# Kernel optimization log

Measured on AMD Instinct MI355X. Metric: run time of the kernel, lower is better.

## Reference

```python
import math
import jax, jax.numpy as jnp
from jax import lax

D_MODEL = 1024
BATCH = 16
SEQ = 2048
DEPTH = 4

GRID_W = 64
CTX_LEN = 256
N_MIXERS = 4
KIND_POOL = 0
KIND_CONV = 1
KIND_MLA = 2
KIND_DIFF = 3
ATTN_KINDS = (KIND_MLA, KIND_DIFF)
Q_BLOCK = 128
ROPE_BASE = 10000.0
NORM_EPS = 1e-6
D_FF = 4 * D_MODEL
POOL_WINDOWS = (2, 4, 8, 16)
POOL_GROUP = D_MODEL // len(POOL_WINDOWS)
CONV_WIDTH = 3
MLA_HEADS = D_MODEL // 128
MLA_NOPE = 128
MLA_ROPE = 64
MLA_V = 128
MLA_Q_LORA = 3 * D_MODEL // 8
MLA_KV_LORA = D_MODEL // 4
MLA_SCALE = (MLA_NOPE + MLA_ROPE) ** -0.5
DIFF_HEADS = D_MODEL // 128
DIFF_HEAD_DIM = D_MODEL // (2 * DIFF_HEADS)
DIFF_SCALE = DIFF_HEAD_DIM ** -0.5


def rms_norm(x, g):
    xf = x.astype(jnp.float32)
    y = xf * lax.rsqrt(jnp.mean(xf * xf, axis=-1, keepdims=True) + NORM_EPS)
    return (y * g.astype(jnp.float32)).astype(x.dtype)


def modulate(h, shift, scale):
    return h * (1.0 + scale) + shift


def axial_rope_tables(rows, rot_dim):
    t = jnp.arange(rows * GRID_W)
    row = (t // GRID_W).astype(jnp.float32)
    col = (t % GRID_W).astype(jnp.float32)
    n = rot_dim // 2
    inv_freq = ROPE_BASE ** (-jnp.arange(0, n, 2, dtype=jnp.float32) / n)

    def table(pos):
        ang = pos[:, None] * inv_freq[None, :]
        ang = jnp.concatenate([ang, ang], axis=-1)
        return (jnp.cos(ang), jnp.sin(ang))

    return table(row) + table(col)


def _rotate(x, cos, sin):
    half = x.shape[-1] // 2
    x1, x2 = x[..., :half], x[..., half:]
    return x * cos + jnp.concatenate([-x2, x1], axis=-1) * sin


def apply_axial_rope(x, rope):
    cos_r, sin_r, cos_c, sin_c = rope
    extra = x.ndim - 3

    def bc(t):
        return t.reshape((1, t.shape[0]) + (1,) * extra + (t.shape[1],))

    n = x.shape[-1] // 2
    xf = x.astype(jnp.float32)
    out = jnp.concatenate([_rotate(xf[..., :n], bc(cos_r), bc(sin_r)),
                           _rotate(xf[..., n:], bc(cos_c), bc(sin_c))], axis=-1)
    return out.astype(x.dtype)


def sweep_query_blocks(fn, *qs):
    b, length = qs[0].shape[:2]
    nb = length // Q_BLOCK
    blocks = tuple(jnp.moveaxis(q.reshape((b, nb, Q_BLOCK) + q.shape[2:]), 1, 0) for q in qs)
    out = lax.map(lambda blk: fn(*blk), blocks)
    return jnp.moveaxis(out, 0, 1).reshape((b, length) + out.shape[3:])


def pool_mixer(h, w_grp, scale):
    b, length, _ = h.shape
    hf = h.astype(jnp.float32)
    cs = jnp.concatenate([jnp.zeros_like(hf[:, :1]), jnp.cumsum(hf, axis=1)], axis=1)
    t = jnp.arange(length)
    parts = []
    for g, w in enumerate(POOL_WINDOWS):
        lo = w // 2
        hi = w - 1 - lo
        start = jnp.clip(t - lo, 0, length)
        end = jnp.clip(t + hi + 1, 0, length)
        sl = slice(g * POOL_GROUP, (g + 1) * POOL_GROUP)
        csg = cs[..., sl]
        win_sum = jnp.take(csg, end, axis=1) - jnp.take(csg, start, axis=1)
        count = (end - start).astype(jnp.float32)[None, :, None]
        parts.append(win_sum / count - hf[..., sl])
    d = jnp.stack(parts, axis=2).astype(h.dtype)
    y = jnp.einsum('blgc,gcd->blgd', d, w_grp).reshape(b, length, D_MODEL)
    return y * scale


def short_conv_mixer(h, w_in, conv_w, w_out):
    length = h.shape[1]
    b_gate, c_gate, v = jnp.split(h @ w_in, 3, axis=-1)
    u = c_gate * v
    pad = CONV_WIDTH // 2
    up = jnp.pad(u, ((0, 0), (pad, pad), (0, 0)))
    z = up[:, 0:length] * conv_w[0]
    for k in range(1, CONV_WIDTH):
        z = z + up[:, k:k + length] * conv_w[k]
    return (b_gate * z) @ w_out


def mla_mixer(h, hc, w_down, g_q, g_kv, w_uq, w_ukv, w_o, rope, need_ctx):
    def parse_q(a_q, rot):
        cq = rms_norm(a_q, g_q)
        q = (cq @ w_uq).reshape(a_q.shape[:2] + (MLA_HEADS, MLA_NOPE + MLA_ROPE))
        qn, qr = q[..., :MLA_NOPE], q[..., MLA_NOPE:]
        if rot is not None:
            qr = apply_axial_rope(qr, rot)
        return qn, qr

    def parse_kv(a_kv, rot):
        ckv = rms_norm(a_kv[..., :MLA_KV_LORA], g_kv)
        kr = a_kv[..., MLA_KV_LORA:]
        if rot is not None:
            kr = apply_axial_rope(kr, rot)
        kv = (ckv @ w_ukv).reshape(a_kv.shape[:2] + (MLA_HEADS, MLA_NOPE + MLA_V))
        return kv[..., :MLA_NOPE], kr, kv[..., MLA_NOPE:]

    def attend(qn, qr, kn, kr, v):
        def blk(qn_b, qr_b):
            s = (jnp.einsum('bqhd,bkhd->bhqk', qn_b, kn, preferred_element_type=jnp.float32)
                 + jnp.einsum('bqhr,bkr->bhqk', qr_b, kr, preferred_element_type=jnp.float32)) * MLA_SCALE
            p = jax.nn.softmax(s, axis=-1).astype(v.dtype)
            return jnp.einsum('bhqk,bkhd->bqhd', p, v)
        o = sweep_query_blocks(blk, qn, qr)
        return o.reshape(o.shape[:2] + (MLA_HEADS * MLA_V,)) @ w_o

    a = h @ w_down
    qn, qr = parse_q(a[..., :MLA_Q_LORA], rope)
    kn, kr, v = parse_kv(a[..., MLA_Q_LORA:], rope)
    if need_ctx:
        ac = hc @ w_down
        qn_c, qr_c = parse_q(ac[..., :MLA_Q_LORA], None)
        kn_c, kr_c, v_c = parse_kv(ac[..., MLA_Q_LORA:], None)
    else:
        kn_c, kr_c, v_c = parse_kv(hc @ w_down[:, MLA_Q_LORA:], None)
    y = attend(qn, qr, jnp.concatenate([kn, kn_c], axis=1), jnp.concatenate([kr, kr_c], axis=1),
               jnp.concatenate([v, v_c], axis=1))
    yc = attend(qn_c, qr_c, kn_c, kr_c, v_c) if need_ctx else None
    return y, yc


def diff_mixer(h, hc, w_qkv, lam_vecs, g_subln, w_o, lam_init, rope, need_ctx):
    lv = lam_vecs.astype(jnp.float32)
    lam = jnp.exp(jnp.sum(lv[0] * lv[1])) - jnp.exp(jnp.sum(lv[2] * lv[3])) + lam_init

    def heads_qk(t):
        return t.reshape(t.shape[:2] + (DIFF_HEADS, 2, DIFF_HEAD_DIM))

    def heads_v(t):
        return t.reshape(t.shape[:2] + (DIFF_HEADS, 2 * DIFF_HEAD_DIM))

    def attend(q, k, v):
        def blk(q_b):
            s = jnp.einsum('bqhjd,bkhjd->bhjqk', q_b, k, preferred_element_type=jnp.float32) * DIFF_SCALE
            p = jax.nn.softmax(s, axis=-1)
            a = p[:, :, 0] - lam * p[:, :, 1]
            return jnp.einsum('bhqk,bkhd->bqhd', a.astype(v.dtype), v)
        o = sweep_query_blocks(blk, q)
        o = rms_norm(o, g_subln) * (1.0 - lam_init)
        return o.reshape(o.shape[:2] + (D_MODEL,)) @ w_o

    q, k, v = jnp.split(h @ w_qkv, 3, axis=-1)
    q = apply_axial_rope(heads_qk(q), rope)
    k = apply_axial_rope(heads_qk(k), rope)
    v = heads_v(v)
    if need_ctx:
        qc, kc, vc = jnp.split(hc @ w_qkv, 3, axis=-1)
        qc = heads_qk(qc)
    else:
        kc, vc = jnp.split(hc @ w_qkv[:, D_MODEL:], 2, axis=-1)
    kc, vc = heads_qk(kc), heads_v(vc)
    y = attend(q, jnp.concatenate([k, kc], axis=1), jnp.concatenate([v, vc], axis=1))
    yc = attend(qc, kc, vc) if need_ctx else None
    return y, yc


def sqrelu_mlp(h, w1, w2):
    return jnp.square(jax.nn.relu(h @ w1)) @ w2


def setup_inputs(seed: int = 0) -> dict:
    key = jax.random.key(seed)
    k = jax.random.split(key, 24)

    def nrm(i, shape, scale):
        return jax.random.normal(k[i], shape, jnp.float32) * scale

    n_pool = len(range(KIND_POOL, DEPTH, N_MIXERS))
    n_conv = len(range(KIND_CONV, DEPTH, N_MIXERS))
    n_mla = len(range(KIND_MLA, DEPTH, N_MIXERS))
    n_diff = len(range(KIND_DIFF, DEPTH, N_MIXERS))
    D = D_MODEL
    return dict(
        x=nrm(0, (BATCH, SEQ, D), 1.0),
        c=nrm(1, (BATCH, D), 1.0),
        ctx=nrm(2, (BATCH, CTX_LEN, D), 1.0),
        c_ctx=nrm(3, (D,), 1.0),
        ada_w=nrm(4, (DEPTH, D, 6 * D), 0.5 * D ** -0.5),
        ada_b=nrm(5, (DEPTH, 6 * D), 0.02),
        norm_g=1.0 + nrm(6, (DEPTH, 4, D), 0.05),
        ffn_w1=nrm(7, (DEPTH, D, D_FF), D ** -0.5),
        ffn_w2=nrm(8, (DEPTH, D_FF, D), D_FF ** -0.5),
        pool_w=nrm(9, (n_pool, len(POOL_WINDOWS), POOL_GROUP, POOL_GROUP), POOL_GROUP ** -0.5),
        pool_scale=1.0 + nrm(10, (n_pool, D), 0.1),
        conv_in_w=nrm(11, (n_conv, D, 3 * D), D ** -0.5),
        conv_w=nrm(12, (n_conv, CONV_WIDTH, D), CONV_WIDTH ** -0.5),
        conv_out_w=nrm(13, (n_conv, D, D), D ** -0.5),
        mla_w_down=nrm(14, (n_mla, D, MLA_Q_LORA + MLA_KV_LORA + MLA_ROPE), D ** -0.5),
        mla_g_q=1.0 + nrm(15, (n_mla, MLA_Q_LORA), 0.05),
        mla_g_kv=1.0 + nrm(16, (n_mla, MLA_KV_LORA), 0.05),
        mla_w_uq=nrm(17, (n_mla, MLA_Q_LORA, MLA_HEADS * (MLA_NOPE + MLA_ROPE)), MLA_Q_LORA ** -0.5),
        mla_w_ukv=nrm(18, (n_mla, MLA_KV_LORA, MLA_HEADS * (MLA_NOPE + MLA_V)), MLA_KV_LORA ** -0.5),
        mla_w_o=nrm(19, (n_mla, MLA_HEADS * MLA_V, D), (MLA_HEADS * MLA_V) ** -0.5),
        diff_w_qkv=nrm(20, (n_diff, D, 3 * D), D ** -0.5),
        diff_lambda=nrm(21, (n_diff, 4, DIFF_HEAD_DIM), 0.1),
        diff_g_subln=1.0 + nrm(22, (n_diff, 2 * DIFF_HEAD_DIM), 0.05),
        diff_w_o=nrm(23, (n_diff, D, D), D ** -0.5),
    )


def reference(x, c, ctx, c_ctx, ada_w, ada_b, norm_g, ffn_w1, ffn_w2, pool_w, pool_scale,
              conv_in_w, conv_w, conv_out_w, mla_w_down, mla_g_q, mla_g_kv, mla_w_uq, mla_w_ukv,
              mla_w_o, diff_w_qkv, diff_lambda, diff_g_subln, diff_w_o):
    rows = x.shape[1] // GRID_W
    rope_mla = axial_rope_tables(rows, MLA_ROPE)
    rope_diff = axial_rope_tables(rows, DIFF_HEAD_DIM)
    silu_c = jax.nn.silu(c)
    silu_cc = jax.nn.silu(c_ctx)
    xc = ctx
    for i in range(DEPTH):
        kind = i % N_MIXERS
        j = i // N_MIXERS
        ctx_out = i < DEPTH - 1
        ctx_in = ctx_out or kind in ATTN_KINDS
        sh_m, sc_m, gt_m, sh_f, sc_f, gt_f = jnp.split(
            (silu_c @ ada_w[i] + ada_b[i])[:, None, :], 6, axis=-1)
        h = modulate(rms_norm(x, norm_g[i, 0]), sh_m, sc_m)
        hc = None
        if ctx_in:
            mc = jnp.split(silu_cc @ ada_w[i] + ada_b[i], 6)
            hc = modulate(rms_norm(xc, norm_g[i, 0]), mc[0], mc[1])
        if kind == KIND_POOL:
            y = pool_mixer(h, pool_w[j], pool_scale[j])
            yc = pool_mixer(hc, pool_w[j], pool_scale[j]) if ctx_out else None
        elif kind == KIND_CONV:
            y = short_conv_mixer(h, conv_in_w[j], conv_w[j], conv_out_w[j])
            yc = short_conv_mixer(hc, conv_in_w[j], conv_w[j], conv_out_w[j]) if ctx_out else None
        elif kind == KIND_MLA:
            y, yc = mla_mixer(h, hc, mla_w_down[j], mla_g_q[j], mla_g_kv[j], mla_w_uq[j],
                              mla_w_ukv[j], mla_w_o[j], rope_mla, ctx_out)
        else:
            lam_init = 0.8 - 0.6 * math.exp(-0.3 * i)
            y, yc = diff_mixer(h, hc, diff_w_qkv[j], diff_lambda[j], diff_g_subln[j], diff_w_o[j],
                               lam_init, rope_diff, ctx_out)
        x = x + gt_m * rms_norm(y, norm_g[i, 1])
        hf = modulate(rms_norm(x, norm_g[i, 2]), sh_f, sc_f)
        x = x + gt_f * rms_norm(sqrelu_mlp(hf, ffn_w1[i], ffn_w2[i]), norm_g[i, 3])
        if ctx_out:
            xc = xc + mc[2] * rms_norm(yc, norm_g[i, 1])
            hcf = modulate(rms_norm(xc, norm_g[i, 2]), mc[3], mc[4])
# ... rest of the reference not shown
```

## Files before the change

### kernel.hip

```cpp
#include <hip/hip_runtime.h>
#include <hip/hip_cooperative_groups.h>
#include <cstdio>
#include <cstdint>
namespace cg = cooperative_groups;

#ifndef MK_ONE_LAUNCH
#define MK_ONE_LAUNCH 1
#endif

#define LAS __attribute__((address_space(3)))
typedef unsigned short bf16_t;
typedef short bf16x8 __attribute__((ext_vector_type(8)));
typedef short s16x4 __attribute__((ext_vector_type(4)));
typedef float f32x4 __attribute__((ext_vector_type(4)));
typedef float f32x16 __attribute__((ext_vector_type(16)));
typedef unsigned u32x4 __attribute__((ext_vector_type(4)));
typedef unsigned u32x2 __attribute__((ext_vector_type(2)));

constexpr int DM = 1024, NB = 16, SEQ = 2048, CTXL = 256, MLAT = NB * SEQ, MCTX = NB * CTXL, MALL = MLAT + MCTX;
constexpr float EPS = 1e-6f;
constexpr int NTHREADS = 512;
#ifndef MLA_NQL
#define MLA_NQL 4
#endif
// ... 319 lines not shown
#pragma unroll
    for (int m = 0; m < 4; ++m) kb[m] = r32 * KP + ((m * 32 + hi * 16) ^ ((r32 & 7) << 4));
#define KROW(j) ((j) < a.nlat ? a.lat0 + 64 * (j) : a.ctx0 + 64 * ((j) - a.nlat))
#define SLOAD(i, j) do { const long rb_ = KROW(j); sr_[i].vs0 = *(const bf16x8*)(a.V + (rb_ + sr) * LDV + sc); sr_[i].vs1 = *(const bf16x8*)(a.V + (rb_ + 32 + sr) * LDV + sc); \
    _Pragma("unroll") for (int c_ = 0; c_ < KCH; ++c_) sr_[i].ks[c_] = *(const bf16x8*)(kptr[c_] + rb_ * kld[c_]); } while (0)
#define SWRITE(b, i) do { *(bf16x8*)(V_lds + (b) * SHM_V + vst0) = sr_[i].vs0; *(bf16x8*)(V_lds + (b) * SHM_V + vst1) = sr_[i].vs1; \
    _Pragma("unroll") for (int c_ = 0; c_ < KCH; ++c_) *(bf16x8*)(K_lds + (b) * SHM_K + kwo[c_]) = sr_[i].ks[c_]; } while (0)
#define RESC(al) do { if (__any((al) < 1.f)) { if (hi == 0) al_l[r32] = (al); asm volatile("s_waitcnt lgkmcnt(0)" ::: "memory"); \
    _Pragma("unroll") for (int d = 0; d < 4; ++d) _Pragma("unroll") for (int r = 0; r < 16; ++r) o[d][r] *= al_l[crow(r, hi)]; } } while (0)
#define QKT(P0, P1, KB) do { P0 = f32x16{}; P1 = f32x16{}; \
    _Pragma("unroll") for (int d0 = 0; d0 < ND0; ++d0) { \
      const bf16x8 b0 = *(const bf16x8*)((KB) + kb[d0 & 3] + (d0 >> 2) * 128); \
      const bf16x8 b1 = *(const bf16x8*)((KB) + kb[d0 & 3] + (d0 >> 2) * 128 + 32 * KP); \
      const bf16x8 qf = (d0 < NQR) ? qr[d0 < NQR ? d0 : 0] : *(const bf16x8*)(QL + (d0 - NQR) * 8192); \
      P0 = __builtin_amdgcn_mfma_f32_32x32x16_bf16(b0, qf, P0, 0, 0, 0); \
      P1 = __builtin_amdgcn_mfma_f32_32x32x16_bf16(b1, qf, P1, 0, 0, 0); } } while (0)
    f32x16 pA0, pA1, pB0, pB1; float mnA, mnB, alA, alB; bf16x8 pa0, pa1, pa2, pa3; const int NT = a.NT;
    constexpr int SE = 0, SO = SDEPTH - 1;
    SLOAD(SE, 0); asm volatile("s_waitcnt vmcnt(0)" ::: "memory"); SWRITE(0, SE); __syncthreads();
    QKT(pA0, pA1, K_lds); partialSM(pA0, pA1, m_reg, mnA, alA, a.C, a.thr);
    SLOAD(SO, 1); if (SDEPTH == 2 && 2 < NT) SLOAD(SE, 2);
    SWRITE(1, SO); __syncthreads();
    for (int j = 1; j + 1 < NT; j += 2) {
        SBAR(); QKT(pB0, pB1, K_lds + SHM_K);
        finishSM(pA0, pA1, alA, l_reg, pa0, pa1, pa2, pa3); SBAR();
        SLOAD(SO, j + SDEPTH); SBAR();
        pv_d0(o, vb0, pa0, pa1, pa2, pa3); partialSM(pB0, pB1, m_reg, mnB, alB, a.C, a.thr);
        __syncthreads(); SWRITE(0, SE);
        RESC(alB); __syncthreads();
        SBAR(); QKT(pA0, pA1, K_lds);
        finishSM(pB0, pB1, alB, l_reg, pa0, pa1, pa2, pa3); SBAR();
        if (SDEPTH == 1 || j + 3 < NT) SLOAD(SE, j + 1 + SDEPTH); SBAR();
        pv_d0(o, vb0 + SHM_V, pa0, pa1, pa2, pa3); partialSM(pA0, pA1, m_reg, mnA, alA, a.C, a.thr);
        __syncthreads(); SWRITE(1, SO);
        RESC(alA); __syncthreads();
    }
    SBAR(); QKT(pB0, pB1, K_lds + SHM_K);
    finishSM(pA0, pA1, alA, l_reg, pa0, pa1, pa2, pa3); SBAR();
    pv_d0(o, vb0, pa0, pa1, pa2, pa3); partialSM(pB0, pB1, m_reg, mnB, alB, a.C, a.thr);
    __syncthreads(); RESC(alB);
    finishSM(pB0, pB1, alB, l_reg, pa0, pa1, pa2, pa3); SBAR();
    pv_d0(o, vb0 + SHM_V, pa0, pa1, pa2, pa3);
    if (hi == 0) li_l[r32] = l_reg; asm volatile("s_waitcnt lgkmcnt(0)" ::: "memory");
#pragma unroll
    for (int r = 0; r < 16; ++r) { const float rl = __builtin_amdgcn_rcpf(li_l[crow(r, hi)]);
#pragma unroll
        for (int d = 0; d < 4; ++d) o[d][r] *= rl; }
    __syncthreads();
#undef KROW
#undef SLOAD
#undef SWRITE
#undef RESC
#undef QKT
}

__device__ __forceinline__ void phase_attn_mla(const Params& p, char* lds) {
    const bf16_t* T1 = (const bf16_t*)(p.ws + WS_T1); bf16_t* O = (bf16_t*)(p.ws + WS_H);
    const int tid = tid_opaque(), wid = tid >> 6, lane = tid & 63, r32 = lane & 31, hi = lane >> 5;
    const float scale = 0.07216878364870322f;
    for (int it = blockIdx.x; it < 1024 + 128; it += gridDim.x) {
        int b, h, row0; AttnArgs a;
        if (it < 1024) {
            int itm = it;
            if (gridDim.x == 256) { const int w = it & 255, rnd = it >> 8, xcd = w & 7, slot = w >> 3; itm = ((rnd * 32 + xcd * 4 + (slot >> 3)) << 3) | (slot & 7); }
            b = itm >> 6; h = (itm >> 3) & 7; const int qb = itm & 7; row0 = b * SEQ + qb * 256; a.nlat = 32; a.NT = 36; }
        else { const int i2 = it - 1024; b = i2 >> 3; h = i2 & 7; row0 = MLAT + b * CTXL; a.nlat = 0; a.NT = 4; }
        a.lat0 = b * SEQ; a.ctx0 = MLAT + b * CTXL;
        a.Q = T1 + T_Q + (size_t)row0 * 1536 + h * 192; a.ldq = 1536;
        a.Kn = T1 + T_KV + h * 256; a.ldk = 2048; a.Kr = T1 + T_KR; a.ldkr = 64;
        a.V = T1 + T_KV + h * 256 + 128; a.ldv = 2048;
        a.C = scale * 1.4426950408889634f; a.thr = 8.f / scale;
        f32x16 o[4];
        attn_core<192, 128, 1536, 2048, 64, 2048, MLA_NQL, 1>(a, lds, o);
        bf16_t* Ow = O + (size_t)(row0 + wid * 32 + 4 * hi) * 1024 + h * 128 + r32;
        asm volatile("" : "+v"(Ow));
#pragma unroll
        for (int r = 0; r < 16; ++r) { bf16_t* Or = Ow + (size_t)((r & 3) + 8 * (r >> 2)) * 1024;
#pragma unroll
            for (int d0 = 0; d0 < 4; ++d0) Or[d0 * 32] = (bf16_t)(cvt_pk_bf16(o[d0][r], 0.f) & 0xffffu); }
    }
}

__device__ __forceinline__ void phase_attn_diff(const Params& p, char* lds) {
    const bf16_t* T1 = (const bf16_t*)(p.ws + WS_T1); bf16_t* O = (bf16_t*)(p.ws + WS_H);
    const int tid = tid_opaque(), wid = tid >> 6, lane = tid & 63, r32 = lane & 31, hi = lane >> 5;
    float* scr0 = (float*)(p.ws + WS_SCR) + ((size_t)blockIdx.x * 512 + tid) * 64;
    const float scale = 0.125f;
    const float lam_init = 0.8f - 0.6f * 0.40656965974059917f;
    float lam;
    { const float* lv = p.diff_lambda; float s1 = 0.f, s2 = 0.f;
      for (int k = 0; k < 64; ++k) { s1 += lv[k] * lv[64 + k]; s2 += lv[128 + k] * lv[192 + k]; }
      lam = expf(s1) - expf(s2) + lam_init; }
    float gs[4];
#pragma unroll
    for (int d0 = 0; d0 < 4; ++d0) gs[d0] = p.diff_g_subln[d0 * 32 + r32] * (1.0f - lam_init);
    for (int it = blockIdx.x; it < 1024; it += gridDim.x) {
        int itm = it;
        if (gridDim.x == 256) { const int w = it & 255, rnd = it >> 8, xcd = w & 7, slot = w >> 3; itm = ((rnd * 32 + xcd * 4 + (slot >> 3)) << 3) | (slot & 7); }
        const int b = itm >> 6, h = (itm >> 3) & 7, qb = itm & 7, row0 = b * SEQ + qb * 256;
#pragma unroll 1
        for (int j = 0; j < 2; ++j) {
            AttnArgs a; a.nlat = 32; a.NT = 36; a.lat0 = b * SEQ; a.ctx0 = MLAT + b * CTXL;
            a.Q = T1 + (size_t)row0 * 3072 + h * 128 + j * 64; a.ldq = 3072;
            a.Kn = T1 + 1024 + h * 128 + j * 64; a.ldk = 3072; a.Kr = a.Kn; a.ldkr = 3072;
            a.V = T1 + 2048 + h * 128; a.ldv = 3072;
            a.C = scale * 1.4426950408889634f; a.thr = 8.f / scale;
            f32x16 o[4];
            attn_core<64, 64, 3072, 3072, 3072, 3072, 0, 2>(a, lds, o);
            float* scr = scr0; asm volatile("" : "+v"(scr));
            if (j == 0) {
#pragma unroll
                for (int r = 0; r < 16; ++r) { f32x4 t = {o[0][r], o[1][r], o[2][r], o[3][r]}; *(f32x4*)(scr + 4 * r) = t; }
            } else {
                bf16_t* Ow = O + (size_t)(row0 + wid * 32 + 4 * hi) * 1024 + h * 128 + r32;
                asm volatile("" : "+v"(Ow));
#pragma unroll
                for (int r = 0; r < 16; ++r) {
                    const f32x4 t = *(const f32x4*)(scr + 4 * r);
                    const float v0 = t[0] - lam * o[0][r], v1 = t[1] - lam * o[1][r], v2 = t[2] - lam * o[2][r], v3 = t[3] - lam * o[3][r];
                    float ss = v0 * v0 + v1 * v1 + v2 * v2 + v3 * v3;
#pragma unroll
                    for (int x = 16; x >= 1; x >>= 1) ss += __shfl_xor(ss, x);
                    const float rs = rsqrtf(ss * (1.0f / 128.0f) + EPS);
                    bf16_t* Or = Ow + (size_t)((r & 3) + 8 * (r >> 2)) * 1024;
                    Or[0] = (bf16_t)(cvt_pk_bf16(v0 * rs * gs[0], 0.f) & 0xffffu); Or[32] = (bf16_t)(cvt_pk_bf16(v1 * rs * gs[1], 0.f) & 0xffffu);
                    Or[64] = (bf16_t)(cvt_pk_bf16(v2 * rs * gs[2], 0.f) & 0xffffu); Or[96] = (bf16_t)(cvt_pk_bf16(v3 * rs * gs[3], 0.f) & 0xffffu);
                }
            }
        }
    }
}

__device__ __forceinline__ const float* xin_row(const Params& p, int row, bool from_input) {
    if (from_input) return row < MLAT ? p.x + (size_t)row * DM : p.ctx + (size_t)(row - MLAT) * DM;
    return row < MLAT ? p.out + (size_t)row * DM : (const float*)(p.ws + WS_XC) + (size_t)(row - MLAT) * DM;
}
__device__ __forceinline__ float* xout_row(const Params& p, int row) {
    return row < MLAT ? p.out + (size_t)row * DM : (float*)(p.ws + WS_XC) + (size_t)(row - MLAT) * DM;
}

__device__ __forceinline__ void phase_rn(const Params& p, int layer, int stage, const bf16_t* Y, int nrows, int npart) {
    const int tid = tid_opaque(), wid = tid >> 6, lane = tid & 63;
    const float* MOD = (const float*)(p.ws + WS_MOD); bf16_t* H = (bf16_t*)(p.ws + WS_H);
    const int gate_c = stage == 0 ? 2 : 5;
    const float* gA = p.norm_g + (layer * 4 + (stage == 0 ? 1 : 3)) * DM;
    const bool has_next = !(layer == 3 && stage == 1);
    const int nl = stage == 0 ? layer : layer + 1;
    const float* gB = p.norm_g + ((has_next ? nl : 0) * 4 + (stage == 0 ? 2 : 0)) * DM;
    const int sh_c = stage == 0 ? 3 : 0, sc_c = stage == 0 ? 4 : 1;
    const bool from_input = (layer == 0 && stage == 0);
    for (int row = (blockIdx.x * 8 + wid) * 2; row < nrows; row += gridDim.x * 16) {
        const int mr = modrow(row);
        const float* xi = xin_row(p, row, from_input); float* xo = xout_row(p, row);
        const bool lat = row < MLAT, xin_bf = lat && !from_input, xout_bf = lat && has_next;
        bf16_t* xb = (bf16_t*)p.out + (size_t)(lat ? row : 0) * 2048;
        const bf16_t* y = Y + (size_t)row * DM;
        const float* mg = MOD + ((size_t)layer * 17 + mr) * 6144 + gate_c * DM;
        u32x2 yw[2][4]; f32x4 xx[2][4], gg[4], gt[4];
#pragma unroll
        for (int q = 0; q < 2; ++q)
#pragma unroll
            for (int i = 0; i < 4; ++i) { yw[q][i] = *(const u32x2*)(y + q * DM + i * 256 + lane * 4); if (xin_bf) { float t4[4]; load_bf4(xb + q * 2048 + i * 256 + lane * 4, t4); xx[q][i] = (f32x4){t4[0], t4[1], t4[2], t4[3]}; } else xx[q][i] = *(const f32x4*)(xi + q * DM + i * 256 + lane * 4); }
#pragma unroll
        for (int i = 0; i < 4; ++i) { gg[i] = *(const f32x4*)(gA + i * 256 + lane * 4); gt[i] = *(const f32x4*)(mg + i * 256 + lane * 4); }
        float yv[2][16]; float ss[2] = {0.f, 0.f};
#pragma unroll
        for (int q = 0; q < 2; ++q)
#pragma unroll
            for (int i = 0; i < 4; ++i) { yv[q][4 * i] = bf_lo(yw[q][i].x); yv[q][4 * i + 1] = bf_hi(yw[q][i].x); yv[q][4 * i + 2] = bf_lo(yw[q][i].y); yv[q][4 * i + 3] = bf_hi(yw[q][i].y); }
        if (npart > 1 && row >= MLAT) {
            const bf16_t* yp = (const bf16_t*)(p.ws + WS_SCR) + (size_t)(row - MLAT) * DM;
#pragma unroll
            for (int q = 0; q < 2; ++q)
#pragma unroll
                for (int i = 0; i < 4; ++i) { float a4[4] = {0.f, 0.f, 0.f, 0.f};
                    for (int k = 0; k < npart; ++k) { float t4[4]; load_bf4(yp + (size_t)k * MCTX * DM + q * DM + i * 256 + lane * 4, t4); a4[0] += t4[0]; a4[1] += t4[1]; a4[2] += t4[2]; a4[3] += t4[3]; }
                    yv[q][4 * i] = a4[0]; yv[q][4 * i + 1] = a4[1]; yv[q][4 * i + 2] = a4[2]; yv[q][4 * i + 3] = a4[3]; }
        }
#pragma unroll
        for (int q = 0; q < 2; ++q)
#pragma unroll
            for (int i = 0; i < 16; ++i) ss[q] += yv[q][i] * yv[q][i];
#pragma unroll
        for (int o = 32; o >= 1; o >>= 1) { ss[0] += __shfl_xor(ss[0], o); ss[1] += __shfl_xor(ss[1], o); }
        float ss2[2] = {0.f, 0.f};
#pragma unroll
        for (int q = 0; q < 2; ++q) { const float r1 = rsqrtf(ss[q] * (1.0f / DM) + EPS);
#pragma unroll
            for (int i = 0; i < 4; ++i) { f32x4 xn;
#pragma unroll
                for (int j = 0; j < 4; ++j) { xn[j] = xx[q][i][j] + gt[i][j] * (yv[q][4 * i + j] * r1 * gg[i][j]); ss2[q] += xn[j] * xn[j]; }
                xx[q][i] = xn; if (xout_bf) store_bf4(xb + q * 2048 + i * 256 + lane * 4, xn[0], xn[1], xn[2], xn[3]); else *(f32x4*)(xo + q * DM + i * 256 + lane * 4) = xn; } }
        if (has_next) {
            const float* msh = MOD + ((size_t)nl * 17 + mr) * 6144 + sh_c * DM; const float* msc = MOD + ((size_t)nl * 17 + mr) * 6144 + sc_c * DM;
            f32x4 gb[4], sh[4], sc[4];
#pragma unroll
            for (int i = 0; i < 4; ++i) { gb[i] = *(const f32x4*)(gB + i * 256 + lane * 4); sh[i] = *(const f32x4*)(msh + i * 256 + lane * 4); sc[i] = *(const f32x4*)(msc + i * 256 + lane * 4); }
#pragma unroll
            for (int o = 32; o >= 1; o >>= 1) { ss2[0] += __shfl_xor(ss2[0], o); ss2[1] += __shfl_xor(ss2[1], o); }
#pragma unroll
            for (int q = 0; q < 2; ++q) { const float r2 = rsqrtf(ss2[q] * (1.0f / DM) + EPS);
#pragma unroll
                for (int i = 0; i < 4; ++i) { float hv[4];
#pragma unroll
                    for (int j = 0; j < 4; ++j) hv[j] = (xx[q][i][j] * r2 * gb[i][j]) * (1.0f + sc[i][j]) + sh[i][j];
                    store_bf4(H + (size_t)(row + q) * DM + i * 256 + lane * 4, hv[0], hv[1], hv[2], hv[3]); } }
        }
    }
}

template <int I> __device__ __forceinline__ void poold_group(const float* xb, const float* RSs, int t0, int len, int lane, const float* g0, const float* msc, bf16_t* Hrow0) {
    constexpr int W = 2 << I, LO = W / 2, HI = W - 1 - LO, NR = 8 + W - 1;
    const int col = I * 256 + lane * 4;
    f32x4 xs[NR];
#pragma unroll
    for (int k = 0; k < NR; ++k) { const int tt = t0 - LO + k; const bool ok = (tt >= 0 && tt < len); const int tc = ok ? tt : t0;
        const f32x4 xx = *(const f32x4*)(xb + (size_t)tc * DM + col); const float rs = ok ? RSs[tc] : 0.f; xs[k] = xx * rs; }
    const f32x4 gg = *(const f32x4*)(g0 + col), sc = *(const f32x4*)(msc + col);
    f32x4 gm;
#pragma unroll
    for (int j = 0; j < 4; ++j) gm[j] = gg[j] * (1.0f + sc[j]);
    f32x4 S = xs[0];
#pragma unroll
    for (int k = 1; k < W; ++k) S += xs[k];
#pragma unroll
    for (int r = 0; r < 8; ++r) {
        const int t = t0 + r; const int ta = max(t - LO, 0), tb = min(t + HI + 1, len); const float inv = 1.0f / (float)(tb - ta);
        const f32x4 d = (S * inv - xs[r + LO]) * gm;
        store_bf4(Hrow0 + (size_t)r * DM + col, d[0], d[1], d[2], d[3]);
        if (r < 7) S += xs[r + W] - xs[r];
    }
}
__device__ __forceinline__ void phase_poold(const Params& p) {
    const int tid = tid_opaque(), wid = tid >> 6, lane = tid & 63;
    const float* MOD = (const float*)(p.ws + WS_MOD); const float* RS = (const float*)(p.ws + WS_RS); bf16_t* H = (bf16_t*)(p.ws + WS_H);
    const float* g0 = p.norm_g;
    for (int row = (blockIdx.x * 8 + wid) * 8; row < MALL; row += gridDim.x * 64) {
        const int mr = modrow(row);
        const int s0 = row < MLAT ? (row & ~(SEQ - 1)) : MLAT + ((row - MLAT) & ~(CTXL - 1)); const int len = row < MLAT ? SEQ : CTXL; const int t0 = row - s0;
        const float* xb = row < MLAT ? p.x + (size_t)s0 * DM : p.ctx + (size_t)(s0 - MLAT) * DM;
        const float* msc = MOD + ((size_t)0 * 17 + mr) * 6144 + 1 * DM;
        bf16_t* Hr = H + (size_t)row * DM;
        poold_group<0>(xb, RS + s0, t0, len, lane, g0, msc, Hr);
        poold_group<1>(xb, RS + s0, t0, len, lane, g0, msc, Hr);
        poold_group<2>(xb, RS + s0, t0, len, lane, g0, msc, Hr);
        poold_group<3>(xb, RS + s0, t0, len, lane, g0, msc, Hr);
    }
}

__device__ __forceinline__ void phase_conv(const Params& p) {
    const int tid = tid_opaque(), wid = tid >> 6, lane = tid & 63;
    const bf16_t* T1 = (const bf16_t*)(p.ws + WS_T1); bf16_t* H = (bf16_t*)(p.ws + WS_H);
    for (int row = (blockIdx.x * 8 + wid) * 8; row < MALL; row += gridDim.x * 64) {
        const int s0 = row < MLAT ? (row & ~(SEQ - 1)) : MLAT + ((row - MLAT) & ~(CTXL - 1)); const int len = row < MLAT ? SEQ : CTXL; const int t0 = row - s0;
#pragma unroll 1
        for (int i = 0; i < 4; ++i) {
            const int col = i * 256 + lane * 4;
            u32x2 cw[10], vw[10], bw[8];
#pragma unroll
            for (int k = 0; k < 10; ++k) { const int tt = t0 - 1 + k; const bool ok = (tt >= 0 && tt < len); const int tc = ok ? tt : t0;
                const bf16_t* rp = T1 + (size_t)(s0 + tc) * 3072; cw[k] = *(const u32x2*)(rp + 1024 + col); vw[k] = *(const u32x2*)(rp + 2048 + col);
                if (!ok) { cw[k].x = 0u; cw[k].y = 0u; } }
#pragma unroll
            for (int r = 0; r < 8; ++r) bw[r] = *(const u32x2*)(T1 + (size_t)(row + r) * 3072 + col);
            const f32x4 w0 = *(const f32x4*)(p.conv_w + col), w1 = *(const f32x4*)(p.conv_w + DM + col), w2 = *(const f32x4*)(p.conv_w + 2 * DM + col);
            f32x4 u[10];
#pragma unroll
            for (int k = 0; k < 10; ++k) { u[k][0] = bf_lo(cw[k].x) * bf_lo(vw[k].x); u[k][1] = bf_hi(cw[k].x) * bf_hi(vw[k].x); u[k][2] = bf_lo(cw[k].y) * bf_lo(vw[k].y); u[k][3] = bf_hi(cw[k].y) * bf_hi(vw[k].y); }
#pragma unroll
            for (int r = 0; r < 8; ++r) { const f32x4 z = u[r] * w0 + u[r + 1] * w1 + u[r + 2] * w2;
                store_bf4(H + (size_t)(row + r) * DM + col, bf_lo(bw[r].x) * z[0], bf_hi(bw[r].x) * z[1], bf_lo(bw[r].y) * z[2], bf_hi(bw[r].y) * z[3]); }
        }
    }
}

__device__ __forceinline__ void phase_mlaprep(const Params& p) {
    const int tid = tid_opaque(), wid = tid >> 6, lane = tid & 63;
    bf16_t* T1 = (bf16_t*)(p.ws + WS_T1); bf16_t* CKV = (bf16_t*)(p.ws + WS_H); const float* rope = (const float*)(p.ws + WS_ROPE);
    for (int row = blockIdx.x * 8 + wid; row < MALL; row += gridDim.x * 8) {
        const bf16_t* ar = T1 + T_AB + (size_t)row * 768;
        float v[12]; float sq = 0.f, skv = 0.f;
#pragma unroll
        for (int i = 0; i < 3; ++i) { const int col = i * 256 + lane * 4; load_bf4(ar + col, v + 4 * i);
            const float s = v[4 * i] * v[4 * i] + v[4 * i + 1] * v[4 * i + 1] + v[4 * i + 2] * v[4 * i + 2] + v[4 * i + 3] * v[4 * i + 3];
            if (col < 384) sq += s; else if (col < 640) skv += s; }
        sq = wave_sum(sq); skv = wave_sum(skv);
        const float rq = rsqrtf(sq * (1.0f / 384.0f) + EPS), rkv = rsqrtf(skv * (1.0f / 256.0f) + EPS);
#pragma unroll
        for (int i = 0; i < 3; ++i) { const int col = i * 256 + lane * 4;
            if (col < 384) { const f32x4 g = *(const f32x4*)(p.mla_g_q + col);
                store_bf4(T1 + T_CQ + (size_t)row * 384 + col, v[4 * i] * rq * g[0], v[4 * i + 1] * rq * g[1], v[4 * i + 2] * rq * g[2], v[4 * i + 3] * rq * g[3]); }
            else if (col < 640) { const int c2 = col - 384; const f32x4 g = *(const f32x4*)(p.mla_g_kv + c2);
                store_bf4(CKV + (size_t)row * 256 + c2, v[4 * i] * rkv * g[0], v[4 * i + 1] * rkv * g[1], v[4 * i + 2] * rkv * g[2], v[4 * i + 3] * rkv * g[3]); }
        }
        {
            float pv[4];
#pragma unroll
            for (int j = 0; j < 4; ++j) pv[j] = __shfl_xor(v[8 + j], 4);
            if (lane >= 32 && lane < 48) {
                const int k = lane - 32; float ov[4];
                if (row < MLAT) {
                    const int t = row & (SEQ - 1); const int pos = (k < 8) ? (t >> 6) : (t & 63);
                    const f32x4 t0 = *(const f32x4*)(rope + (pos * 16 + 4 * (k & 3)) * 2), t1 = *(const f32x4*)(rope + (pos * 16 + 4 * (k & 3)) * 2 + 4);
                    const float cs[4] = {t0[0], t0[2], t1[0], t1[2]}, sn[4] = {t0[1], t0[3], t1[1], t1[3]};
#pragma unroll
                    for (int j = 0; j < 4; ++j) ov[j] = (k & 4) ? (v[8 + j] * cs[j] + pv[j] * sn[j]) : (v[8 + j] * cs[j] - pv[j] * sn[j]);
                } else {
#pragma unroll
                    for (int j = 0; j < 4; ++j) ov[j] = v[8 + j];
                }
                store_bf4(T1 + T_KR + (size_t)row * 64 + 4 * k, ov[0], ov[1], ov[2], ov[3]);
            }
        }
    }
}

__device__ __forceinline__ void conv_wt(const float* src, int K, int N, int Npad, bf16_t* dst, float* tile, int rot) {
    const int tid = tid_opaque(), G = gridDim.x;
    const int ntn = Npad / 64, ntk = K / 64, ntiles = ntn * ntk;
    for (int u = (blockIdx.x + G - (rot % G)) % G; u < ntiles; u += G) {
        const int kt = u / ntn, nt_ = u % ntn, k0 = kt * 64, n0 = nt_ * 64;
        const int r = tid >> 4, c4 = (tid & 15) * 4;
#pragma unroll
        for (int pss = 0; pss < 2; ++pss) { const int rr = r + pss * 32; f32x4 v = {0.f, 0.f, 0.f, 0.f};
            if (n0 + c4 < N) v = *(const f32x4*)(src + (size_t)(k0 + rr) * N + n0 + c4);
            tile[rr * 65 + c4 + 0] = v[0]; tile[rr * 65 + c4 + 1] = v[1]; tile[rr * 65 + c4 + 2] = v[2]; tile[rr * 65 + c4 + 3] = v[3]; }
        __syncthreads();
        { const int n = tid >> 3, k8 = (tid & 7) * 8; float t[8];
#pragma unroll
          for (int j = 0; j < 8; ++j) t[j] = tile[(k8 + j) * 65 + n];
          u32x4 w; w.x = cvt_pk_bf16(t[0], t[1]); w.y = cvt_pk_bf16(t[2], t[3]); w.z = cvt_pk_bf16(t[4], t[5]); w.w = cvt_pk_bf16(t[6], t[7]);
          *(u32x4*)(dst + (size_t)(n0 + n) * K + k0 + k8) = w; }
        __syncthreads();
    }
}

__device__ __forceinline__ void phase_prep(const Params& p, char* lds) {
    const int tid = tid_opaque(), wid = tid >> 6, lane = tid & 63, G = gridDim.x;
    float* fl = (float*)lds;
    if (blockIdx.x < 96) {
        { f32x4 cvv[9];
#pragma unroll
          for (int q = 0; q < 9; ++q) { const int idx = tid + q * NTHREADS; const int r = idx >> 8, k4 = (idx & 255) * 4; cvv[q] = (idx < 17 * 256) ? *(const f32x4*)(r < 16 ? p.c + r * 1024 + k4 : p.c_ctx + k4) : (f32x4){0.f, 0.f, 0.f, 0.f}; }
#pragma unroll
          for (int q = 0; q < 9; ++q) { const int idx = tid + q * NTHREADS; const int r = idx >> 8, k4 = (idx & 255) * 4;
              if (idx < 17 * 256) {
#pragma unroll
                  for (int j = 0; j < 4; ++j) fl[(k4 + j) * 17 + r] = cvv[q][j] / (1.0f + expf(-cvv[q][j])); } } }
        __syncthreads();
        float* MOD = (float*)(p.ws + WS_MOD);
        for (int u = blockIdx.x; u < 96; u += G) {
            const int layer = u / 24, cb = u % 24, col0 = cb * 256 + wid * 32 + (lane & 7) * 4, kq = lane >> 3;
            float acc[17][4];
#pragma unroll
            for (int r = 0; r < 17; ++r)
#pragma unroll
                for (int j = 0; j < 4; ++j) acc[r][j] = 0.f;
            const float* W = p.ada_w + (size_t)layer * 1024 * 6144 + col0;
#pragma unroll 8
            for (int itk = 0; itk < 128; ++itk) { const int k = kq + 8 * itk; const f32x4 w = *(const f32x4*)(W + (size_t)k * 6144);
#pragma unroll
                for (int r = 0; r < 17; ++r) { const float s = fl[k * 17 + r];
#pragma unroll
                    for (int j = 0; j < 4; ++j) acc[r][j] += s * w[j]; } }
#pragma unroll
            for (int r = 0; r < 17; ++r)
#pragma unroll
                for (int j = 0; j < 4; ++j) { float v = acc[r][j]; v += __shfl_xor(v, 8); v += __shfl_xor(v, 16); v += __shfl_xor(v, 32); acc[r][j] = v; }
            if (kq == 0) { const f32x4 bb = *(const f32x4*)(p.ada_b + layer * 6144 + col0);
#pragma unroll
                for (int r = 0; r < 17; ++r) { f32x4 o = {acc[r][0] + bb[0], acc[r][1] + bb[1], acc[r][2] + bb[2], acc[r][3] + bb[3]}; *(f32x4*)(MOD + ((size_t)layer * 17 + r) * 6144 + col0) = o; } }
        }
        __syncthreads();
    }
    if (blockIdx.x == G - 1) {
        float* rt = (float*)(p.ws + WS_ROPE);
        for (int idx = tid; idx < 1024; idx += NTHREADS) { const int pos = idx >> 4, f = idx & 15; const float inv = powf(10000.0f, -(float)f / 16.0f); const float ang = (float)pos * inv;
            rt[idx * 2] = cosf(ang); rt[idx * 2 + 1] = sinf(ang); }
    }
    { float* RS = (float*)(p.ws + WS_RS);
      for (int row = (blockIdx.x * 8 + wid) * 4; row < MALL; row += G * 32) { const float* xi = xin_row(p, row, true); f32x4 xx[4][4];
#pragma unroll
          for (int q = 0; q < 4; ++q)
#pragma unroll
              for (int i = 0; i < 4; ++i) xx[q][i] = *(const f32x4*)(xi + q * DM + i * 256 + lane * 4);
          float ss[4] = {0.f, 0.f, 0.f, 0.f};
#pragma unroll
          for (int q = 0; q < 4; ++q)
#pragma unroll
              for (int i = 0; i < 4; ++i) ss[q] += xx[q][i][0] * xx[q][i][0] + xx[q][i][1] * xx[q][i][1] + xx[q][i][2] * xx[q][i][2] + xx[q][i][3] * xx[q][i][3];
#pragma unroll
          for (int o = 32; o >= 1; o >>= 1) { ss[0] += __shfl_xor(ss[0], o); ss[1] += __shfl_xor(ss[1], o); ss[2] += __shfl_xor(ss[2], o); ss[3] += __shfl_xor(ss[3], o); }
          if (lane < 4) RS[row + lane] = rsqrtf((lane == 0 ? ss[0] : lane == 1 ? ss[1] : lane == 2 ? ss[2] : ss[3]) * (1.0f / DM) + EPS); } }
    bf16_t* W = (bf16_t*)(p.ws + WS_W);
    int rot = 96;
    for (int l = 0; l < 4; ++l) {
        conv_wt(p.ffn_w1 + (size_t)l * 1024 * 4096, 1024, 4096, 4096, W + W_FFN + (size_t)l * 8388608, fl, rot); rot += 1024;
        conv_wt(p.ffn_w2 + (size_t)l * 4096 * 1024, 4096, 1024, 1024, W + W_FFN + (size_t)l * 8388608 + 4194304, fl, rot); rot += 1024;
    }
    for (int g = 0; g < 4; ++g) { conv_wt(p.pool_w + (size_t)g * 65536, 256, 256, 256, W + W_POOL + (size_t)g * 65536, fl, rot); rot += 16; }
    conv_wt(p.conv_in_w, 1024, 3072, 3072, W + W_CIN, fl, rot); rot += 768;
    conv_wt(p.conv_out_w, 1024, 1024, 1024, W + W_COUT, fl, rot); rot += 256;
    conv_wt(p.mla_w_down, 1024, 704, 768, W + W_DOWN, fl, rot); rot += 192;
    conv_wt(p.mla_w_uq, 384, 1536, 1536, W + W_UQ, fl, rot); rot += 144;
    conv_wt(p.mla_w_ukv, 256, 2048, 2048, W + W_UKV, fl, rot); rot += 128;
    conv_wt(p.mla_w_o, 1024, 1024, 1024, W + W_MO, fl, rot); rot += 256;
    conv_wt(p.diff_w_qkv, 1024, 3072, 3072, W + W_DQKV, fl, rot); rot += 768;
    conv_wt(p.diff_w_o, 1024, 1024, 1024, W + W_DO, fl, rot);
}

__device__ __forceinline__ void grid_barrier(unsigned* cnt, unsigned target) {
    asm volatile("s_waitcnt vmcnt(0) lgkmcnt(0)" ::: "memory");
    __syncthreads();
    if (threadIdx.x < 64) {
        if (threadIdx.x == 0) {
            __builtin_amdgcn_fence(__ATOMIC_RELEASE, "agent");
            asm volatile("s_waitcnt vmcnt(0)" ::: "memory");
            __hip_atomic_fetch_add(cnt, 1u, __ATOMIC_RELAXED, __HIP_MEMORY_SCOPE_AGENT);
            while (__hip_atomic_load(cnt, __ATOMIC_RELAXED, __HIP_MEMORY_SCOPE_AGENT) < target) __builtin_amdgcn_s_sleep(1);
        }
        __builtin_amdgcn_fence(__ATOMIC_ACQUIRE, "agent");
        asm volatile("s_waitcnt vmcnt(0)" ::: "memory");
    }
    __syncthreads();
}

enum { T_PREP = 0, T_POOLD, T_GEMM, T_RN, T_CONV, T_MLAPREP, T_ATTN_MLA, T_ATTN_DIFF };
constexpr int N_PHASES = 31;

__global__ void __launch_bounds__(NTHREADS, 2) mk_fwd(Params p_arg) {
    extern __shared__ __attribute__((aligned(16))) unsigned char shm[];
    LAS unsigned char* ldsl = (LAS unsigned char*)shm; char* ldsg = (char*)shm;
    const int ph_lo = p_arg.ph_lo, ph_hi = p_arg.ph_hi; unsigned char* const wsb = p_arg.ws;
    bf16_t* H = (bf16_t*)(wsb + WS_H); bf16_t* T1 = (bf16_t*)(wsb + WS_T1); const bf16_t* W = (const bf16_t*)(wsb + WS_W);
    const float* rope = (const float*)(wsb + WS_ROPE);
    unsigned nbar = 0; unsigned* barcnt = (unsigned*)(wsb + WS_BAR);
    for (int ph = ph_lo; ph < ph_hi; ++ph) {
        const Params* pp = (const Params*)__builtin_amdgcn_kernarg_segment_ptr(); asm volatile("" : "+s"(pp));
        const Params& p = *pp;
        int type = T_GEMM, sync = 1, layer = 0, stage = 0, nrows = MALL, npart = 1; const bf16_t* Y = T1;
        GemmP g; g.A = H; g.Bt = W; g.lda = 1024; g.ldb = 1024; g.K = 1024; g.nM = 144; g.nN = 4; g.a_pn_off = 0; g.ksplit = 1; g.a_tiled = 0; g.rev = 0; g.magicN = 16384;
        EpiP e; e.O = T1; e.ldo = 1024; e.mode = 0; e.colscale = nullptr; e.rope = rope; e.Opart = (bf16_t*)(wsb + WS_SCR);
        switch (ph) {
        case 0: type = T_PREP; break;
        case 1: type = T_POOLD; break;
        case 2: g.Bt = W + W_POOL; g.ldb = 256; g.K = 256; g.a_pn_off = 256; e.colscale = p.pool_scale; break;
        case 3: type = T_RN; layer = 0; stage = 0; Y = T1; break;
        case 4: case 11: case 21: case 28: { const int l = ph == 4 ? 0 : ph == 11 ? 1 : ph == 21 ? 2 : 3;
            g.Bt = W + W_FFN + (size_t)l * 8388608; g.nN = 16; g.magicN = 4096; g.nM = l == 3 ? 128 : 144; e.ldo = 4096; e.mode = 1; } break;
        case 5: case 12: case 22: case 29: { const int l = ph == 5 ? 0 : ph == 12 ? 1 : ph == 22 ? 2 : 3;
            g.A = T1; g.lda = 4096; g.Bt = W + W_FFN + (size_t)l * 8388608 + 4194304; g.ldb = 4096; g.K = 4096; g.nM = l == 3 ? 128 : 144; g.ksplit = l == 3 ? 1 : 4; g.a_tiled = 1; e.O = H; } break;
        case 6: type = T_RN; layer = 0; stage = 1; Y = H; npart = 4; break;
        case 7: g.Bt = W + W_CIN; g.nN = 12; g.magicN = 5462; e.ldo = 3072; break;
        case 8: type = T_CONV; break;
        case 9: g.Bt = W + W_COUT; g.ksplit = 4; break;
        case 10: type = T_RN; layer = 1; stage = 0; Y = T1; npart = 4; break;
        case 13: type = T_RN; layer = 1; stage = 1; Y = H; npart = 4; break;
        case 14: g.Bt = W + W_DOWN; g.nN = 3; g.magicN = 21846; e.O = T1 + T_AB; e.ldo = 768; break;
        case 15: type = T_MLAPREP; break;
        case 16: g.A = T1 + T_CQ; g.lda = 384; g.Bt = W + W_UQ; g.ldb = 384; g.K = 384; g.nN = 6; g.magicN = 10923; e.O = T1 + T_Q; e.ldo = 1536; e.mode = 3; break;
        case 17: sync = 0; g.rev = 1; g.A = H; g.lda = 256; g.Bt = W + W_UKV; g.ldb = 256; g.K = 256; g.nN = 8; g.magicN = 8192; e.O = T1 + T_KV; e.ldo = 2048; break;
        case 18: type = T_ATTN_MLA; break;
        case 19: g.Bt = W + W_MO; g.ksplit = 4; break;
        case 20: type = T_RN; layer = 2; stage = 0; Y = T1; npart = 4; break;
        case 23: type = T_RN; layer = 2; stage = 1; Y = H; npart = 4; break;
        case 24: g.Bt = W + W_DQKV; g.nN = 12; g.magicN = 5462; e.ldo = 3072; e.mode = 2; break;
        case 25: type = T_ATTN_DIFF; break;
        case 26: g.Bt = W + W_DO; g.nM = 128; break;
        case 27: type = T_RN; layer = 3; stage = 0; Y = T1; nrows = MLAT; break;
        case 30: type = T_RN; layer = 3; stage = 1; Y = H; nrows = MLAT; break;
        default: break;
        }
        if (ph > ph_lo && sync) { if (ph_hi > N_PHASES) cg::this_grid().sync(); else { ++nbar; grid_barrier(barcnt, nbar * gridDim.x); } }
#ifdef REPEAT_MASK
        for (int rep_ = 0; rep_ < (((REPEAT_MASK) >> ph) & 1 ? 2 : 1); ++rep_) {
        if (rep_) cg::this_grid().sync();
#endif
        switch (type) {
#ifndef PH_MASK
#define PH_MASK 0xff
#endif
#if PH_MASK & 1
        case T_PREP: phase_prep(p, ldsg); break;
#endif
#if PH_MASK & 2
        case T_POOLD: phase_poold(p); break;
#endif
#if PH_MASK & 4
        case T_GEMM: gemm_phase(ldsl, g, e); break;
#endif
#if PH_MASK & 8
        case T_RN: phase_rn(p, layer, stage, Y, nrows, npart); break;
#endif
#if PH_MASK & 16
        case T_CONV: phase_conv(p); break;
#endif
#if PH_MASK & 32
        case T_MLAPREP: phase_mlaprep(p); break;
#endif
#if PH_MASK & 64
        case T_ATTN_MLA: phase_attn_mla(p, ldsg); break;
#endif
#if PH_MASK & 128
        case T_ATTN_DIFF: phase_attn_diff(p, ldsg); break;
#endif
        }
#ifdef REPEAT_MASK
        }
#endif
    }
}

extern "C" void kernel_launch(void* const* d_in, const int* in_sizes, int n_in, void* d_out, int out_size, void* d_ws, size_t ws_size, hipStream_t stream) {
    static int grid = 0;
    if (grid == 0) {
        if (n_in != 24 || out_size != MLAT * DM || ws_size < WS_END) { fprintf(stderr, "kernel_launch: unexpected shapes (n_in %d out %d ws %zu need %zu)\n", n_in, out_size, ws_size, (size_t)WS_END); grid = -1; return; }
        if (hipFuncSetAttribute((const void*)mk_fwd, hipFuncAttributeMaxDynamicSharedMemorySize, LDS_BYTES) != hipSuccess) { fprintf(stderr, "kernel_launch: hipFuncSetAttribute failed\n"); grid = -1; return; }
        int dev = 0, cus = 0, per_cu = 0;
        (void)hipGetDevice(&dev); (void)hipDeviceGetAttribute(&cus, hipDeviceAttributeMultiprocessorCount, dev);
        (void)hipOccupancyMaxActiveBlocksPerMultiprocessor(&per_cu, (const void*)mk_fwd, NTHREADS, LDS_BYTES);
        if (per_cu < 1) { fprintf(stderr, "kernel_launch: occupancy query says %d blocks per CU\n", per_cu); per_cu = 1; }
        (void)hipGetLastError();
        grid = cus * 1;
        if (grid > 256) grid = 256;
    }
    if (grid < 0) return;
    Params p{};
    const float** pp = (const float**)&p;
    for (int i = 0; i < 24; ++i) pp[i] = (const float*)d_in[i];
    p.out = (float*)d_out; p.ws = (unsigned char*)d_ws;
#if MK_ONE_LAUNCH
    (void)hipMemsetAsync((char*)d_ws + WS_BAR, 0, 256, stream);
    p.ph_lo = 0; p.ph_hi = N_PHASES;
    void* args[] = {&p};
    hipError_t e = hipLaunchCooperativeKernel((const void*)mk_fwd, dim3(grid), dim3(NTHREADS), args, LDS_BYTES, stream);
    if (e != hipSuccess) fprintf(stderr, "cooperative launch failed: %s (grid %d)\n", hipGetErrorString(e), grid);
#else
    for (int ph = 0; ph < N_PHASES; ++ph) {
        p.ph_lo = ph; p.ph_hi = ph + 1;
        hipLaunchKernelGGL(mk_fwd, dim3(grid), dim3(NTHREADS), LDS_BYTES, stream, p);
    }
#endif
}
```

Measured before the change: 5.627 ms.

## Split pool/conv work per column group, batch MLA prep loads, drop bf16 residual path

The pooling and conv phases now give each wave one 256-column group of an 8-row block instead of all four, which multiplies the number of parallel tasks. The MLA prep phase loads four rows' inputs up front before computing, to overlap memory latency. The residual-norm phase drops the bf16 copy of latent residuals kept in the output buffer and always reads and writes fp32. Kernel params are read through a constant-address-space pointer so they can be loaded with scalar loads. Together these trade more redundant index math and fp32 residual traffic for more parallelism and simpler loads.

Measured after the change: 5.546 ms. Within noise of the previous version (-1.4%).

```diff
diff --git a/kernel.hip b/kernel.hip
--- a/kernel.hip
+++ b/kernel.hip
@@ -495,15 +495,13 @@
     for (int row = (blockIdx.x * 8 + wid) * 2; row < nrows; row += gridDim.x * 16) {
         const int mr = modrow(row);
         const float* xi = xin_row(p, row, from_input); float* xo = xout_row(p, row);
-        const bool lat = row < MLAT, xin_bf = lat && !from_input, xout_bf = lat && has_next;
-        bf16_t* xb = (bf16_t*)p.out + (size_t)(lat ? row : 0) * 2048;
         const bf16_t* y = Y + (size_t)row * DM;
         const float* mg = MOD + ((size_t)layer * 17 + mr) * 6144 + gate_c * DM;
         u32x2 yw[2][4]; f32x4 xx[2][4], gg[4], gt[4];
 #pragma unroll
         for (int q = 0; q < 2; ++q)
 #pragma unroll
-            for (int i = 0; i < 4; ++i) { yw[q][i] = *(const u32x2*)(y + q * DM + i * 256 + lane * 4); if (xin_bf) { float t4[4]; load_bf4(xb + q * 2048 + i * 256 + lane * 4, t4); xx[q][i] = (f32x4){t4[0], t4[1], t4[2], t4[3]}; } else xx[q][i] = *(const f32x4*)(xi + q * DM + i * 256 + lane * 4); }
+            for (int i = 0; i < 4; ++i) { yw[q][i] = *(const u32x2*)(y + q * DM + i * 256 + lane * 4); xx[q][i] = *(const f32x4*)(xi + q * DM + i * 256 + lane * 4); }
 #pragma unroll
         for (int i = 0; i < 4; ++i) { gg[i] = *(const f32x4*)(gA + i * 256 + lane * 4); gt[i] = *(const f32x4*)(mg + i * 256 + lane * 4); }
         float yv[2][16]; float ss[2] = {0.f, 0.f};
@@ -533,7 +531,7 @@
             for (int i = 0; i < 4; ++i) { f32x4 xn;
 #pragma unroll
                 for (int j = 0; j < 4; ++j) { xn[j] = xx[q][i][j] + gt[i][j] * (yv[q][4 * i + j] * r1 * gg[i][j]); ss2[q] += xn[j] * xn[j]; }
-                xx[q][i] = xn; if (xout_bf) store_bf4(xb + q * 2048 + i * 256 + lane * 4, xn[0], xn[1], xn[2], xn[3]); else *(f32x4*)(xo + q * DM + i * 256 + lane * 4) = xn; } }
+                xx[q][i] = xn; *(f32x4*)(xo + q * DM + i * 256 + lane * 4) = xn; } }
         if (has_next) {
             const float* msh = MOD + ((size_t)nl * 17 + mr) * 6144 + sh_c * DM; const float* msc = MOD + ((size_t)nl * 17 + mr) * 6144 + sc_c * DM;
             f32x4 gb[4], sh[4], sc[4];
@@ -578,26 +576,27 @@
     const int tid = tid_opaque(), wid = tid >> 6, lane = tid & 63;
     const float* MOD = (const float*)(p.ws + WS_MOD); const float* RS = (const float*)(p.ws + WS_RS); bf16_t* H = (bf16_t*)(p.ws + WS_H);
     const float* g0 = p.norm_g;
-    for (int row = (blockIdx.x * 8 + wid) * 8; row < MALL; row += gridDim.x * 64) {
+    for (int task = blockIdx.x * 8 + wid; task < (MALL / 8) * 4; task += gridDim.x * 8) {
+        const int row = (task >> 2) * 8, grp = task & 3;
         const int mr = modrow(row);
         const int s0 = row < MLAT ? (row & ~(SEQ - 1)) : MLAT + ((row - MLAT) & ~(CTXL - 1)); const int len = row < MLAT ? SEQ : CTXL; const int t0 = row - s0;
         const float* xb = row < MLAT ? p.x + (size_t)s0 * DM : p.ctx + (size_t)(s0 - MLAT) * DM;
         const float* msc = MOD + ((size_t)0 * 17 + mr) * 6144 + 1 * DM;
         bf16_t* Hr = H + (size_t)row * DM;
-        poold_group<0>(xb, RS + s0, t0, len, lane, g0, msc, Hr);
-        poold_group<1>(xb, RS + s0, t0, len, lane, g0, msc, Hr);
-        poold_group<2>(xb, RS + s0, t0, len, lane, g0, msc, Hr);
-        poold_group<3>(xb, RS + s0, t0, len, lane, g0, msc, Hr);
+        if (grp == 0) poold_group<0>(xb, RS + s0, t0, len, lane, g0, msc, Hr);
+        else if (grp == 1) poold_group<1>(xb, RS + s0, t0, len, lane, g0, msc, Hr);
+        else if (grp == 2) poold_group<2>(xb, RS + s0, t0, len, lane, g0, msc, Hr);
+        else poold_group<3>(xb, RS + s0, t0, len, lane, g0, msc, Hr);
     }
 }
 
 __device__ __forceinline__ void phase_conv(const Params& p) {
     const int tid = tid_opaque(), wid = tid >> 6, lane = tid & 63;
     const bf16_t* T1 = (const bf16_t*)(p.ws + WS_T1); bf16_t* H = (bf16_t*)(p.ws + WS_H);
-    for (int row = (blockIdx.x * 8 + wid) * 8; row < MALL; row += gridDim.x * 64) {
+    for (int task = blockIdx.x * 8 + wid; task < (MALL / 8) * 4; task += gridDim.x * 8) {
+        const int row = (task >> 2) * 8;
         const int s0 = row < MLAT ? (row & ~(SEQ - 1)) : MLAT + ((row - MLAT) & ~(CTXL - 1)); const int len = row < MLAT ? SEQ : CTXL; const int t0 = row - s0;
-#pragma unroll 1
-        for (int i = 0; i < 4; ++i) {
+        { const int i = task & 3;
             const int col = i * 256 + lane * 4;
             u32x2 cw[10], vw[10], bw[8];
 #pragma unroll
@@ -620,11 +619,18 @@
 __device__ __forceinline__ void phase_mlaprep(const Params& p) {
     const int tid = tid_opaque(), wid = tid >> 6, lane = tid & 63;
     bf16_t* T1 = (bf16_t*)(p.ws + WS_T1); bf16_t* CKV = (bf16_t*)(p.ws + WS_H); const float* rope = (const float*)(p.ws + WS_ROPE);
-    for (int row = blockIdx.x * 8 + wid; row < MALL; row += gridDim.x * 8) {
-        const bf16_t* ar = T1 + T_AB + (size_t)row * 768;
+    for (int row4 = (blockIdx.x * 8 + wid) * 4; row4 < MALL; row4 += gridDim.x * 32) {
+      u32x2 araw[4][3];
+#pragma unroll
+      for (int q = 0; q < 4; ++q)
+#pragma unroll
+        for (int i = 0; i < 3; ++i) araw[q][i] = *(const u32x2*)(T1 + T_AB + (size_t)(row4 + q) * 768 + i * 256 + lane * 4);
+#pragma unroll
+      for (int q = 0; q < 4; ++q) {
+        const int row = row4 + q;
         float v[12]; float sq = 0.f, skv = 0.f;
 #pragma unroll
-        for (int i = 0; i < 3; ++i) { const int col = i * 256 + lane * 4; load_bf4(ar + col, v + 4 * i);
+        for (int i = 0; i < 3; ++i) { const int col = i * 256 + lane * 4; v[4 * i] = bf_lo(araw[q][i].x); v[4 * i + 1] = bf_hi(araw[q][i].x); v[4 * i + 2] = bf_lo(araw[q][i].y); v[4 * i + 3] = bf_hi(araw[q][i].y);
             const float s = v[4 * i] * v[4 * i] + v[4 * i + 1] * v[4 * i + 1] + v[4 * i + 2] * v[4 * i + 2] + v[4 * i + 3] * v[4 * i + 3];
             if (col < 384) sq += s; else if (col < 640) skv += s; }
         sq = wave_sum(sq); skv = wave_sum(skv);
@@ -655,6 +661,7 @@
                 store_bf4(T1 + T_KR + (size_t)row * 64 + 4 * k, ov[0], ov[1], ov[2], ov[3]);
             }
         }
+      }
     }
 }
 
@@ -779,8 +786,13 @@
     const float* rope = (const float*)(wsb + WS_ROPE);
     unsigned nbar = 0; unsigned* barcnt = (unsigned*)(wsb + WS_BAR);
     for (int ph = ph_lo; ph < ph_hi; ++ph) {
-        const Params* pp = (const Params*)__builtin_amdgcn_kernarg_segment_ptr(); asm volatile("" : "+s"(pp));
-        const Params& p = *pp;
+#if defined(__HIP_DEVICE_COMPILE__)
+        typedef const __attribute__((address_space(4))) Params* KArgP;
+        KArgP pp = (KArgP)__builtin_amdgcn_kernarg_segment_ptr(); asm volatile("" : "+s"(pp));
+        const Params p = *pp;
+#else
+        const Params p = p_arg;
+#endif
         int type = T_GEMM, sync = 1, layer = 0, stage = 0, nrows = MALL, npart = 1; const bf16_t* Y = T1;
         GemmP g; g.A = H; g.Bt = W; g.lda = 1024; g.ldb = 1024; g.K = 1024; g.nM = 144; g.nN = 4; g.a_pn_off = 0; g.ksplit = 1; g.a_tiled = 0; g.rev = 0; g.magicN = 16384;
         EpiP e; e.O = T1; e.ldo = 1024; e.mode = 0; e.colscale = nullptr; e.rope = rope; e.Opart = (bf16_t*)(wsb + WS_SCR);
```
